# Kernel tuning notes

Hardware: AMD Instinct MI355X
Metric: run time of the kernel (lower is better)

## Reference

```python
import math
import jax, jax.numpy as jnp
from jax import lax

D_MODEL = 1024
BATCH = 2
SEQ = 8192
DEPTH = 1
DEC_BATCH = 4
DEC_SEQ = 8192

ATT_HEADS = 8
HEAD_DIM = 64
ATT_WIDTH = ATT_HEADS * HEAD_DIM
SSM_WIDTH = D_MODEL - ATT_WIDTH
SSM_GROUP_CH = 16
SSM_GROUPS = SSM_WIDTH // SSM_GROUP_CH
SSM_STATE = 64
MIX_WIDTH = ATT_WIDTH + SSM_WIDTH
IN_COLS = 3 * ATT_WIDTH + SSM_WIDTH
D_FF = 4 * D_MODEL
PLE_DIM = 256
NUM_BUCKETS = 32
REL_MAX_DISTANCE = 1024
DIL_WINDOWS = (128, 512, 2048)
DIL_RATES = (1, 4, 16)
DT_MIN = 0.001
DT_MAX = 0.1
RMS_EPS = 1e-6
NEG_INF = -1e30


def rms_norm(x, g):
    x32 = x.astype(jnp.float32)
    y = x32 * lax.rsqrt(jnp.mean(x32 * x32, axis=-1, keepdims=True) + RMS_EPS)
    return (y * g.astype(jnp.float32)).astype(x.dtype)


def t5_bucket(rel):
    half = NUM_BUCKETS // 2
    n = -rel
    ret = jnp.where(n < 0, half, 0)
    n = jnp.abs(n)
    max_exact = half // 2
    nf = jnp.maximum(n, 1).astype(jnp.float32)
    large = max_exact + (jnp.log(nf / max_exact) / math.log(REL_MAX_DISTANCE / max_exact)
                         * (half - max_exact)).astype(jnp.int32)
    large = jnp.minimum(large, half - 1)
    return ret + jnp.where(n < max_exact, n, large)


def dilated_branch(q, k, v, rel_bias, window, dilation):
    Bn, S, H, E = q.shape
    radius = window // (2 * dilation)
    blk = radius
    L = S // dilation
    nb = -(-L // blk)
    Lp = nb * blk

    def split(t):
        return t.reshape(Bn, L, dilation, H, E)

    qb = jnp.pad(split(q), ((0, 0), (0, Lp - L), (0, 0), (0, 0), (0, 0))).reshape(Bn, nb, blk, dilation, H, E)

    def windows(t):
        tp = jnp.pad(split(t), ((0, 0), (blk, Lp - L + blk), (0, 0), (0, 0), (0, 0)))
        tp = tp.reshape(Bn, nb + 2, blk, dilation, H, E)
        return jnp.concatenate([tp[:, :-2], tp[:, 1:-1], tp[:, 2:]], axis=2)

    kw = windows(k)
    vw = windows(v)
    offset = jnp.arange(3 * blk)[None, :] - blk - jnp.arange(blk)[:, None]
    key_m = (jnp.arange(nb)[:, None] - 1) * blk + jnp.arange(3 * blk)[None, :]
    mask = (jnp.abs(offset) <= radius)[None] & ((key_m >= 0) & (key_m < L))[:, None, :]
    bias = rel_bias[t5_bucket(offset * dilation)].astype(jnp.float32).transpose(2, 0, 1)
    s = jnp.einsum('bnqrhe,bnkrhe->bnrhqk', qb, kw) * (HEAD_DIM ** -0.5) + bias
    s = jnp.where(mask[None, :, None, None], s, NEG_INF)
    m = jnp.max(s, axis=-1, keepdims=True)
    pr = jnp.exp(s - m)
    den = jnp.sum(pr, axis=-1)
    o = jnp.einsum('bnrhqk,bnkrhe->bnqrhe', pr, vw) / den.transpose(0, 1, 4, 2, 3)[..., None]
    lse = (m[..., 0] + jnp.log(den)).transpose(0, 1, 4, 2, 3)
    o = o.reshape(Bn, Lp, dilation, H, E)[:, :L].reshape(Bn, S, H, E)
    lse = lse.reshape(Bn, Lp, dilation, H)[:, :L].reshape(Bn, S, H)
    return o, lse


def attention_mixer(q, k, v, rel_bias):
    Bn, S, _ = q.shape
    q = q.astype(jnp.float32).reshape(Bn, S, ATT_HEADS, HEAD_DIM)
    k = k.astype(jnp.float32).reshape(Bn, S, ATT_HEADS, HEAD_DIM)
    v = v.astype(jnp.float32).reshape(Bn, S, ATT_HEADS, HEAD_DIM)
    outs, lses = [], []
    for w, d in zip(DIL_WINDOWS, DIL_RATES):
        o, l = dilated_branch(q, k, v, rel_bias, w, d)
        outs.append(o)
        lses.append(l)
    wts = jax.nn.softmax(jnp.stack(lses, axis=0), axis=0)
    o = jnp.sum(wts[..., None] * jnp.stack(outs, axis=0), axis=0)
    return o.reshape(Bn, S, ATT_WIDTH)


def _complex_affine_combine(e1, e2):
    a1r, a1i, b1r, b1i = e1
    a2r, a2i, b2r, b2i = e2
    return (a2r * a1r - a2i * a1i,
            a2r * a1i + a2i * a1r,
            a2r * b1r - a2i * b1i + b2r,
            a2r * b1i + a2i * b1r + b2i)


def ssm_direction(u, a_re, a_im, log_dt, b_re, b_im, c_re, c_im, reverse):
    f32 = jnp.float32
    a_re = a_re.astype(f32)
    a_im = a_im.astype(f32)
    dt = jnp.exp(log_dt.astype(f32))[:, None]
    mag = jnp.exp(a_re * dt)
    ab_re = mag * jnp.cos(a_im * dt)
    ab_im = mag * jnp.sin(a_im * dt)
    inv = 1.0 / (a_re * a_re + a_im * a_im)
    f_re = ((ab_re - 1.0) * a_re + ab_im * a_im) * inv
    f_im = (ab_im * a_re - (ab_re - 1.0) * a_im) * inv
    b_re = b_re.astype(f32)
    b_im = b_im.astype(f32)
    bb_re = f_re[..., None] * b_re - f_im[..., None] * b_im
    bb_im = f_re[..., None] * b_im + f_im[..., None] * b_re
    bu_re = jnp.einsum('bsgh,gnh->bsgn', u, bb_re)
    bu_im = jnp.einsum('bsgh,gnh->bsgn', u, bb_im)
    elems = (jnp.broadcast_to(ab_re, bu_re.shape), jnp.broadcast_to(ab_im, bu_re.shape), bu_re, bu_im)
    _, _, h_re, h_im = lax.associative_scan(_complex_affine_combine, elems, reverse=reverse, axis=1)
    return (jnp.einsum('bsgn,ghn->bsgh', h_re, c_re.astype(f32))
            - jnp.einsum('bsgn,ghn->bsgh', h_im, c_im.astype(f32)))


def ssm_mixer(u, a_re, a_im, log_dt, b_re, b_im, c_re, c_im, d, w_glu, b_glu):
    Bn, S, _ = u.shape
    u32 = u.astype(jnp.float32).reshape(Bn, S, SSM_GROUPS, SSM_GROUP_CH)
    y = d.astype(jnp.float32) * u32
    for direction in range(2):
        y = y + ssm_direction(u32, a_re[direction], a_im[direction], log_dt[direction],
                              b_re[direction], b_im[direction], c_re[direction], c_im[direction],
                              reverse=(direction == 1))
    g = jax.nn.gelu(y.reshape(Bn, S, SSM_WIDTH))
    out = g * jax.nn.sigmoid(g @ w_glu.astype(jnp.float32) + b_glu.astype(jnp.float32))
    return out


def encoder_layer(h, p_i, rel_bias, g_mix, w_in, a_re, a_im, log_dt, b_re, b_im, c_re, c_im, d,
                  w_glu, b_glu, g_att_out, g_ssm_out, w_out, g_mlp, w_mlp1, w_mlp2,
                  g_ple, w_ple_gate, w_ple_proj):
    a = rms_norm(h, g_mix)
    z = a @ w_in
    q = z[..., :ATT_WIDTH]
    k = z[..., ATT_WIDTH:2 * ATT_WIDTH]
    v = z[..., 2 * ATT_WIDTH:3 * ATT_WIDTH]
    u = z[..., 3 * ATT_WIDTH:]
    att = attention_mixer(q, k, v, rel_bias).astype(h.dtype)
    ssm = ssm_mixer(u, a_re, a_im, log_dt, b_re, b_im, c_re, c_im, d, w_glu, b_glu).astype(h.dtype)
    mix = jnp.concatenate([rms_norm(att, g_att_out), rms_norm(ssm, g_ssm_out)], axis=-1)
    h = h + mix @ w_out
    f = rms_norm(h, g_mlp)
    h = h + jnp.square(jax.nn.relu(f @ w_mlp1)) @ w_mlp2
    e = rms_norm(h, g_ple)
    h = h + jax.nn.sigmoid(e @ w_ple_gate) * (p_i @ w_ple_proj)
    return h


def encoder_trunk(x, p, weights):
    (rel_bias, g_mix, w_in, ssm_a_re, ssm_a_im, ssm_log_dt, ssm_b_re, ssm_b_im, ssm_c_re, ssm_c_im,
     ssm_d, w_glu, b_glu, g_att_out, g_ssm_out, w_out, g_mlp, w_mlp1, w_mlp2, g_ple, w_ple_gate,
     w_ple_proj, g_final) = weights
    h = x
    for i in range(DEPTH):
        h = encoder_layer(h, p[i], rel_bias, g_mix[i], w_in[i], ssm_a_re[i], ssm_a_im[i], ssm_log_dt[i],
                          ssm_b_re[i], ssm_b_im[i], ssm_c_re[i], ssm_c_im[i], ssm_d[i], w_glu[i], b_glu[i],
                          g_att_out[i], g_ssm_out[i], w_out[i], g_mlp[i], w_mlp1[i], w_mlp2[i],
                          g_ple[i], w_ple_gate[i], w_ple_proj[i])
    return rms_norm(h, g_final)


def setup_inputs(seed: int = 0) -> dict:
    key = jax.random.key(seed)
    ks = jax.random.split(key, 32)
    f32 = jnp.float32

    def nrm(k, shape, s):
        return jax.random.normal(k, shape, f32) * s

    G, N, HC = SSM_GROUPS, SSM_STATE, SSM_GROUP_CH
    n_idx = jnp.arange(N, dtype=f32)
    return {
        'x_prompt': nrm(ks[0], (BATCH, SEQ, D_MODEL), 1.0),
        'x_sample': nrm(ks[1], (DEC_BATCH, DEC_SEQ, D_MODEL), 1.0),
        'p_prompt': nrm(ks[2], (DEPTH, BATCH, SEQ, PLE_DIM), 1.0),
        'p_sample': nrm(ks[3], (DEPTH, DEC_BATCH, DEC_SEQ, PLE_DIM), 1.0),
        'rel_bias': nrm(ks[4], (NUM_BUCKETS, ATT_HEADS), 0.5),
        'g_mix': 1.0 + nrm(ks[5], (DEPTH, D_MODEL), 0.02),
        'w_in': nrm(ks[6], (DEPTH, D_MODEL, IN_COLS), D_MODEL ** -0.5),
        'ssm_a_re': -0.5 + nrm(ks[7], (DEPTH, 2, G, N), 0.01),
        'ssm_a_im': math.pi * n_idx + nrm(ks[8], (DEPTH, 2, G, N), 0.01),
        'ssm_log_dt': jax.random.uniform(ks[9], (DEPTH, 2, G), f32, math.log(DT_MIN), math.log(DT_MAX)),
        'ssm_b_re': nrm(ks[10], (DEPTH, 2, G, N, HC), (2 * HC) ** -0.5),
        'ssm_b_im': nrm(ks[11], (DEPTH, 2, G, N, HC), (2 * HC) ** -0.5),
        'ssm_c_re': nrm(ks[12], (DEPTH, 2, G, HC, N), N ** -0.5),
        'ssm_c_im': nrm(ks[13], (DEPTH, 2, G, HC, N), N ** -0.5),
        'ssm_d': nrm(ks[14], (DEPTH, G, HC), 0.5),
        'w_glu': nrm(ks[15], (DEPTH, SSM_WIDTH, SSM_WIDTH), SSM_WIDTH ** -0.5),
        'b_glu': nrm(ks[16], (DEPTH, SSM_WIDTH), 0.02),
        'g_att_out': 1.0 + nrm(ks[17], (DEPTH, ATT_WIDTH), 0.02),
        'g_ssm_out': 1.0 + nrm(ks[18], (DEPTH, SSM_WIDTH), 0.02),
        'w_out': nrm(ks[19], (DEPTH, MIX_WIDTH, D_MODEL), MIX_WIDTH ** -0.5),
        'g_mlp': 1.0 + nrm(ks[20], (DEPTH, D_MODEL), 0.02),
        'w_mlp1': nrm(ks[21], (DEPTH, D_MODEL, D_FF), D_MODEL ** -0.5),
        'w_mlp2': nrm(ks[22], (DEPTH, D_FF, D_MODEL), D_FF ** -0.5),
        'g_ple': 1.0 + nrm(ks[23], (DEPTH, D_MODEL), 0.02),
        'w_ple_gate': nrm(ks[24], (DEPTH, D_MODEL, D_MODEL), D_MODEL ** -0.5),
        'w_ple_proj': nrm(ks[25], (DEPTH, PLE_DIM, D_MODEL), PLE_DIM ** -0.5),
        'g_final': 1.0 + nrm(ks[26], (D_MODEL,), 0.02),
    }


def reference(x_prompt, x_sample, p_prompt, p_sample, rel_bias, g_mix, w_in, ssm_a_re, ssm_a_im, ssm_log_dt,
              ssm_b_re, ssm_b_im, ssm_c_re, ssm_c_im, ssm_d, w_glu, b_glu, g_att_out, g_ssm_out, w_out,
              g_mlp, w_mlp1, w_mlp2, g_ple, w_ple_gate, w_ple_proj, g_final):
    weights = (rel_bias, g_mix, w_in, ssm_a_re, ssm_a_im, ssm_log_dt, ssm_b_re, ssm_b_im, ssm_c_re, ssm_c_im,
               ssm_d, w_glu, b_glu, g_att_out, g_ssm_out, w_out, g_mlp, w_mlp1, w_mlp2, g_ple, w_ple_gate,
               w_ple_proj, g_final)
    y_prompt = encoder_trunk(x_prompt, p_prompt, weights)
    y_sample = encoder_trunk(x_sample, p_sample, weights)
    return (y_prompt, y_sample)
```

## Files before the change

kernel.hip:

```cpp
#include <hip/hip_runtime.h>
#include <hip/hip_cooperative_groups.h>
namespace cg = cooperative_groups;
#include <cstdio>
#include <cstdint>
#include <cmath>

typedef unsigned short bf16_t;
typedef short bf16x8 __attribute__((ext_vector_type(8)));
typedef float f32x4 __attribute__((ext_vector_type(4)));
typedef unsigned u32x2 __attribute__((ext_vector_type(2)));
typedef unsigned u32x4 __attribute__((ext_vector_type(4)));

constexpr int NT = 49152, SEQ = 8192, NSEQ = 6, NPROMPT = 16384;
constexpr int D = 1024, DFF = 4096, PLE = 256, INC = 2048, AW = 512, SW = 512;
constexpr int NH = 8, HD = 64, NG = 32, GC = 16, NS = 64;
constexpr int TCH = 16, NCHT = NT / TCH  , NCHS = SEQ / TCH  ;
constexpr float EPS = 1e-6f;
constexpr float LOG2E = 1.4426950408889634f;
constexpr float C2 = 0.125f * LOG2E;

constexpr size_t MiB = 1u << 20;
constexpr size_t WS_BIAS = 0;
constexpr size_t WS_PW = 64 * 1024;
constexpr size_t WS_BB = 1 * MiB;
// ... 371 lines not shown
    const bf16_t* GB; const float* bglu; bf16_t* MIX; float* SSQS;
    __device__ __forceinline__ void operator()(AccT& acc, const pg8::Unit& u, int wr, int wc, int fr, int fq) const {
        EPI_ROWS( float sq = 0.f;
            EPI_COLS( f32x4 g0, g1; unpack8(*(const u32x4*)(GB + (size_t)row * SW + col), g0, g1); const f32x4 b0 = *(const f32x4*)(bglu + col), b1 = *(const f32x4*)(bglu + col + 4);
                f32x4 o0, o1; o0.x = g0.x * sigm(v0.x + b0.x); o0.y = g0.y * sigm(v0.y + b0.y); o0.z = g0.z * sigm(v0.z + b0.z); o0.w = g0.w * sigm(v0.w + b0.w);
                o1.x = g1.x * sigm(v1.x + b1.x); o1.y = g1.y * sigm(v1.y + b1.y); o1.z = g1.z * sigm(v1.z + b1.z); o1.w = g1.w * sigm(v1.w + b1.w);
                sq += sumsq4(o0) + sumsq4(o1); *(u32x4*)(MIX + (size_t)row * D + AW + col) = pack8(o0, o1); )
            sq = red_fq(sq); if (fq == 0) SSQS[(size_t)row * 8 + u.pn * 4 + wc] = sq; )
    }
};
struct EpiOut {
    static constexpr bool PERM = true, AFTER_DRAIN = false; __device__ static bool zero_after(const pg8::Unit& u) { return u.kh != 0; }
    const float *xp, *xs; const float *SSQA, *SSQS; bf16_t* H1B; float* SSQ1;
    __device__ __forceinline__ void operator()(AccT& acc, const pg8::Unit& u, int wr, int wc, int fr, int fq) const {
        if (u.kh == 0) {
            EPI_ROWS( const float rsa = 1.0f / sqrtf(sum8f(SSQA + (size_t)row * 8) * (1.0f / AW) + EPS), rss = 1.0f / sqrtf(sum8f(SSQS + (size_t)row * 8) * (1.0f / SW) + EPS); const float r = rsa / rss;
                EPI_COLS( v0 = v0 * r; v1 = v1 * r; ) )
        } else {
            EPI_ROWS( const float rss = 1.0f / sqrtf(sum8f(SSQS + (size_t)row * 8) * (1.0f / SW) + EPS); float sq = 0.f; const float* xr = xrow(xp, xs, row, D);
                EPI_COLS( const f32x4 o0 = *(const f32x4*)(xr + col) + v0 * rss, o1 = *(const f32x4*)(xr + col + 4) + v1 * rss;
                    sq += sumsq4(o0) + sumsq4(o1); *(u32x4*)(H1B + (size_t)row * D + col) = pack8(o0, o1); )
                sq = red_fq(sq); if (fq == 0) SSQ1[(size_t)row * 16 + u.pn * 4 + wc] = sq; )
        }
    }
};
struct EpiMlp1 {
    static constexpr bool PERM = true, AFTER_DRAIN = false; __device__ static bool zero_after(const pg8::Unit&) { return true; }
    const float* SSQ1; bf16_t* HID;
    __device__ __forceinline__ void operator()(AccT& acc, const pg8::Unit& u, int wr, int wc, int fr, int fq) const {
        EPI_ROWS( const float rs = 1.0f / sqrtf(sum16f(SSQ1 + (size_t)row * 16) * (1.0f / D) + EPS);
            EPI_COLS( f32x4 a = v0 * rs, b = v1 * rs; a.x = fmaxf(a.x, 0.f); a.y = fmaxf(a.y, 0.f); a.z = fmaxf(a.z, 0.f); a.w = fmaxf(a.w, 0.f); b.x = fmaxf(b.x, 0.f); b.y = fmaxf(b.y, 0.f); b.z = fmaxf(b.z, 0.f); b.w = fmaxf(b.w, 0.f);
                *(u32x4*)(HID + (size_t)row * DFF + col) = pack8(a * a, b * b); ) )
    }
};
struct EpiMlp2 {
    static constexpr bool PERM = true, AFTER_DRAIN = false; __device__ static bool zero_after(const pg8::Unit&) { return true; }
    const bf16_t* H1B; bf16_t* H2B; float* SSQ2;
    __device__ __forceinline__ void operator()(AccT& acc, const pg8::Unit& u, int wr, int wc, int fr, int fq) const {
        EPI_ROWS( float sq = 0.f;
            EPI_COLS( f32x4 h0, h1; unpack8(*(const u32x4*)(H1B + (size_t)row * D + col), h0, h1); const f32x4 o0 = h0 + v0, o1 = h1 + v1;
                sq += sumsq4(o0) + sumsq4(o1); *(u32x4*)(H2B + (size_t)row * D + col) = pack8(o0, o1); )
            sq = red_fq(sq); if (fq == 0) SSQ2[(size_t)row * 16 + u.pn * 4 + wc] = sq; )
    }
};
struct EpiPP {
    static constexpr bool PERM = true, AFTER_DRAIN = false; __device__ static bool zero_after(const pg8::Unit&) { return true; }
    bf16_t* PP;
    __device__ __forceinline__ void operator()(AccT& acc, const pg8::Unit& u, int wr, int wc, int fr, int fq) const {
        EPI_ROWS( EPI_COLS( *(u32x4*)(PP + (size_t)row * D + col) = pack8(v0, v1); ) )
    }
};
struct EpiGate {
    static constexpr bool PERM = true, AFTER_DRAIN = false; __device__ static bool zero_after(const pg8::Unit&) { return true; }
    const float* SSQ2; const bf16_t* H2B; const bf16_t* PP; float* H3F;
    __device__ __forceinline__ void operator()(AccT& acc, const pg8::Unit& u, int wr, int wc, int fr, int fq) const {
        EPI_ROWS( const float rs = 1.0f / sqrtf(sum16f(SSQ2 + (size_t)row * 16) * (1.0f / D) + EPS);
            EPI_COLS( f32x4 h0, h1, p0, p1; unpack8(*(const u32x4*)(H2B + (size_t)row * D + col), h0, h1); unpack8(*(const u32x4*)(PP + (size_t)row * D + col), p0, p1);
                f32x4 o0, o1; o0.x = h0.x + sigm(v0.x * rs) * p0.x; o0.y = h0.y + sigm(v0.y * rs) * p0.y; o0.z = h0.z + sigm(v0.z * rs) * p0.z; o0.w = h0.w + sigm(v0.w * rs) * p0.w;
                o1.x = h1.x + sigm(v1.x * rs) * p1.x; o1.y = h1.y + sigm(v1.y * rs) * p1.y; o1.z = h1.z + sigm(v1.z * rs) * p1.z; o1.w = h1.w + sigm(v1.w * rs) * p1.w;
                *(f32x4*)(H3F + (size_t)row * D + col) = o0; *(f32x4*)(H3F + (size_t)row * D + col + 4) = o1; ) )
    }
};

__device__ __forceinline__ void ph_final(const float* __restrict__ H3F, const float* __restrict__ gf, float* __restrict__ out) {
    const int tidf = tid_fresh(), lane = tidf & 63;
    for (int row = blockIdx.x * 8 + (tidf >> 6); row < NT; row += gridDim.x * 8) {
        const f32x4* xr = (const f32x4*)(H3F + (size_t)row * D) + lane;
        float s = 0.f; f32x4 v[4];
#pragma unroll
        for (int j = 0; j < 4; ++j) { v[j] = xr[64 * j]; s += v[j].x * v[j].x + v[j].y * v[j].y + v[j].z * v[j].z + v[j].w * v[j].w; }
        s = wave_sum(s); const float rs = 1.0f / sqrtf(s * (1.0f / D) + EPS);
        f32x4* o = (f32x4*)(out + (size_t)row * D) + lane; const f32x4* g4 = (const f32x4*)gf + lane;
#pragma unroll
        for (int j = 0; j < 4; ++j) o[64 * j] = v[j] * rs * g4[64 * j];
    }
}


typedef float f32x16 __attribute__((ext_vector_type(16)));
typedef short v4i16_t __attribute__((ext_vector_type(4)));
typedef float f32x2_t __attribute__((ext_vector_type(2))); typedef __bf16 bf16x2_t __attribute__((ext_vector_type(2)));
__device__ __forceinline__ unsigned cvtpk_s(float lo, float hi) { f32x2_t v = {lo, hi}; bf16x2_t b = __builtin_convertvector(v, bf16x2_t); return __builtin_bit_cast(unsigned, b); }
constexpr int ATT_CT_BYTES = 3 * 5 * 4 * 64 * 16;
constexpr int ATT_V_OFF = ATT_CT_BYTES, ATT_V_BYTES = 4096, ATT_LDS = ATT_V_OFF + 8 * ATT_V_BYTES;
__device__ __forceinline__ void ph_attn(PG8_LAS unsigned char* lds, const bf16_t* __restrict__ QB, const bf16_t* __restrict__ KB, const bf16_t* __restrict__ VB, const float* __restrict__ bias,
                                        bf16_t* MIX, float* AM, float* AL, float* __restrict__ SSQA) {
    const int tid = tid_fresh(), lane = tid & 63, wid = __builtin_amdgcn_readfirstlane(tid >> 6), q = lane & 31, hi = lane >> 5;
    PG8_LAS unsigned char* vt = lds + ATT_V_OFF + wid * ATT_V_BYTES;
    const int vrow = lane >> 3, vch = lane & 7;
    PG8_LAS unsigned char* vwr = vt + (vch >> 2) * 2048 + vrow * 64 + (vch & 3) * 16;
    PG8_LAS unsigned char* vrd = vt + (4 * hi + ((lane & 15) >> 2)) * 64 + (16 * ((lane >> 4) & 1) + 4 * (lane & 3)) * 2;
    int last_h = -1;
    for (int it = blockIdx.x; it < NH * NSEQ * 16; it += gridDim.x) {
        const int h = it & 7, sw = it >> 3, sq_ = sw >> 4, w = sw & 15;
        if (h != last_h) {
            __syncthreads();
            for (int e = tid; e < 3 * 5 * 4 * 64 * 4; e += NTHR) {
                const int el = e & 3, ln = (e >> 2) & 63, rq = (e >> 8) & 3, tb = e >> 10, ti = tb % 5, b = tb / 5;
                const int r16 = 4 * rq + el, kv = (r16 & 3) + 8 * (r16 >> 2) + 4 * (ln >> 5), off = 32 * (ti - 2) + kv - (ln & 31);
                ((PG8_LAS float*)lds)[e] = (off >= -64 && off <= 64) ? bias[(b * NH + h) * 129 + off + 64] : -1e30f;
            }
            __syncthreads(); last_h = h;
        }
        const int p0 = w * 512; const size_t seqbase = (size_t)sq_ * SEQ;
#pragma unroll 1
        for (int b = 0; b < 3; ++b) {
            const int dsh = 2 * b, L = SEQ >> dsh;
#pragma unroll 1
            for (int tq = 0; tq < 2; ++tq) {
                const int ti = wid + 8 * tq;
                int r, m0;
                if (b == 0) { r = 0; m0 = p0 + 32 * ti; } else if (b == 1) { r = ti & 3; m0 = (p0 >> 2) + 32 * (ti >> 2); } else { r = ti; m0 = p0 >> 4; }
                const size_t qtok = seqbase + ((size_t)(m0 + q) << dsh) + r;
                bf16x8 qf[4];
#pragma unroll
                for (int s4 = 0; s4 < 4; ++s4) qf[s4] = *(const bf16x8*)(QB + qtok * AW + h * HD + 16 * s4 + 8 * hi);
                float m_run = -1e30f, l_part = 0.f; f32x16 o0, o1;
#pragma unroll
                for (int e = 0; e < 16; ++e) { o0[e] = 0.f; o1[e] = 0.f; }
                bf16x8 kf[4]; u32x4 vr[4];
#define ATT_LOADKV(KT) do { const int mk0_ = m0 + 32 * (KT); const int mkc_ = (mk0_ >= 0 && mk0_ < L) ? mk0_ : m0; \
                    const bf16_t* kp_ = KB + (seqbase + ((size_t)(mkc_ + q) << dsh) + r) * AW + h * HD + 8 * hi; \
                    _Pragma("unroll") for (int s4 = 0; s4 < 4; ++s4) kf[s4] = *(const bf16x8*)(kp_ + 16 * s4); \
                    _Pragma("unroll") for (int j4 = 0; j4 < 4; ++j4) vr[j4] = *(const u32x4*)(VB + (seqbase + ((size_t)(mkc_ + 8 * j4 + vrow) << dsh) + r) * AW + h * HD + 8 * vch); } while (0)
#pragma unroll 1
                for (int i = 0; i < 5; ++i) {
                    const int kt = (i == 0) ? 0 : ((i & 1) ? -((i + 1) >> 1) : (i >> 1));
                    const int mk0 = m0 + 32 * kt; const bool valid = (mk0 >= 0) && (mk0 < L);
                    ATT_LOADKV(kt);
                    f32x16 acc;
                    { const PG8_LAS f32x4* cp = (const PG8_LAS f32x4*)(lds + ((b * 5 + kt + 2) * 4) * 1024 + lane * 16);
#pragma unroll
                      for (int rq = 0; rq < 4; ++rq) { const f32x4 c4 = cp[rq * 64]; acc[4 * rq] = c4.x; acc[4 * rq + 1] = c4.y; acc[4 * rq + 2] = c4.z; acc[4 * rq + 3] = c4.w; } }
#pragma unroll
                    for (int s4 = 0; s4 < 4; ++s4) acc = __builtin_amdgcn_mfma_f32_32x32x16_bf16(kf[s4], qf[s4], acc, 0, 0, 0);
                    if (!valid) {
#pragma unroll
                        for (int e = 0; e < 16; ++e) acc[e] = -1e30f;
                    }
#pragma unroll
                    for (int j4 = 0; j4 < 4; ++j4) *(PG8_LAS u32x4*)(vwr + j4 * 512) = vr[j4];
                    float tm = acc[0];
#pragma unroll
                    for (int e = 1; e < 16; ++e) tm = fmaxf(tm, acc[e]);
                    tm = fmaxf(tm, __shfl_xor(tm, 32));
                    const float mn = fmaxf(m_run, tm), sc = exp2f(m_run - mn); m_run = mn;
                    float rs = 0.f;
#pragma unroll
                    for (int e = 0; e < 16; ++e) { acc[e] = exp2f(acc[e] - mn); rs += acc[e]; }
                    l_part = l_part * sc + rs;
#pragma unroll
                    for (int e = 0; e < 16; ++e) { o0[e] *= sc; o1[e] *= sc; }
                    u32x4 pw0, pw1;
                    pw0.x = cvtpk_s(acc[0], acc[1]); pw0.y = cvtpk_s(acc[2], acc[3]); pw0.z = cvtpk_s(acc[4], acc[5]); pw0.w = cvtpk_s(acc[6], acc[7]);
                    pw1.x = cvtpk_s(acc[8], acc[9]); pw1.y = cvtpk_s(acc[10], acc[11]); pw1.z = cvtpk_s(acc[12], acc[13]); pw1.w = cvtpk_s(acc[14], acc[15]);
                    const bf16x8 pb0 = __builtin_bit_cast(bf16x8, pw0), pb1 = __builtin_bit_cast(bf16x8, pw1);
                    asm volatile("s_waitcnt lgkmcnt(0)" ::: "memory");
#define ATT_VTR(off) __builtin_amdgcn_ds_read_tr16_b64_v4i16((PG8_LAS v4i16_t*)(vrd + (off)))
#define ATT_VF(lo4, hi4) (bf16x8){lo4[0], lo4[1], lo4[2], lo4[3], hi4[0], hi4[1], hi4[2], hi4[3]}
                    { const v4i16_t a0 = ATT_VTR(0), a1 = ATT_VTR(512), a2 = ATT_VTR(1024), a3 = ATT_VTR(1536);
                      const v4i16_t c0 = ATT_VTR(2048), c1 = ATT_VTR(2048 + 512), c2 = ATT_VTR(2048 + 1024), c3 = ATT_VTR(2048 + 1536);
                      o0 = __builtin_amdgcn_mfma_f32_32x32x16_bf16(ATT_VF(a0, a1), pb0, o0, 0, 0, 0);
                      o0 = __builtin_amdgcn_mfma_f32_32x32x16_bf16(ATT_VF(a2, a3), pb1, o0, 0, 0, 0);
                      o1 = __builtin_amdgcn_mfma_f32_32x32x16_bf16(ATT_VF(c0, c1), pb0, o1, 0, 0, 0);
                      o1 = __builtin_amdgcn_mfma_f32_32x32x16_bf16(ATT_VF(c2, c3), pb1, o1, 0, 0, 0); }
                    asm volatile("s_waitcnt lgkmcnt(0)" ::: "memory");
                }
                const float l_b = l_part + __shfl_xor(l_part, 32);
                float fa = 0.f, fc, mm = m_run, ln = l_b;
                if (b > 0) { const float pm = AM[qtok * NH + h], pl = AL[qtok * NH + h]; mm = fmaxf(pm, m_run); fa = pl * exp2f(pm - mm); fc = exp2f(m_run - mm); ln = fa + l_b * fc; }
                else fc = 1.f;
                const float inv = 1.0f / ln; fa *= inv; fc *= inv;
                bf16_t* op = MIX + qtok * D + h * HD + 4 * hi;
                float ssq = 0.f;
#pragma unroll
                for (int dt = 0; dt < 2; ++dt)
#pragma unroll
                    for (int rq = 0; rq < 4; ++rq) {
                        f32x4 v;
                        if (dt == 0) v = (f32x4){o0[4 * rq], o0[4 * rq + 1], o0[4 * rq + 2], o0[4 * rq + 3]}; else v = (f32x4){o1[4 * rq], o1[4 * rq + 1], o1[4 * rq + 2], o1[4 * rq + 3]};
                        v = v * fc;
                        bf16_t* pp_ = op + 32 * dt + 8 * rq;
                        if (b > 0) { const u32x2 pw = *(const u32x2*)pp_; v = v + (f32x4){bflo(pw.x), bfhi(pw.x), bflo(pw.y), bfhi(pw.y)} * fa; }
                        ssq += sumsq4(v);
                        u32x2 w2; w2.x = cvtpk_s(v.x, v.y); w2.y = cvtpk_s(v.z, v.w); *(u32x2*)pp_ = w2;
                    }
                if (b < 2) { if (hi == 0) { AM[qtok * NH + h] = mm; AL[qtok * NH + h] = ln; } }
                else { ssq += __shfl_xor(ssq, 32); if (hi == 0) SSQA[qtok * NH + h] = ssq; }
            }
            __syncthreads();
        }
    }
#undef ATT_LOADKV
#undef ATT_VTR
#undef ATT_VF
}

__device__ __forceinline__ void ph_scan(const bf16_t* __restrict__ SB, const float* __restrict__ PW, bf16_t* __restrict__ UH) {
    for (size_t ii = GTID; ii < (size_t)NSEQ * NG * 2 * NS; ii += GSIZE) {
        const int i = (int)ii;
        const int n = i % NS, dir = (i / NS) % 2, g = (i / (2 * NS)) % NG, s = i / (2 * NS * NG);
        const float* pw = PW + ((size_t)((g * 2 + dir) * NS + n) * 17 + 16) * 2;
        const float ar = pw[0], ai = pw[1];
        float hr = 0.f, hi = 0.f;
        const size_t base = (size_t)g * NCHT + (size_t)s * NCHS; const int colo = dir * 128 + 2 * n;
        for (int t = 0; t < NCHS; ++t) {
            const int c = dir == 0 ? t : NCHS - 1 - t;
            *(unsigned*)(UH + (base + c) * 512 + 256 + colo) = pk2(hr, hi);
            const unsigned w = *(const unsigned*)(SB + (base + c) * 256 + colo);
            const float sr = bflo(w), si = bfhi(w);
            const float nr = ar * hr - ai * hi + sr, ni = ar * hi + ai * hr + si;
            hr = nr; hi = ni;
        }
    }
}


constexpr int LDS_BYTES = 147456;
struct Args { const float* in[27]; float* out; unsigned char* ws; };
template <class Epi>
__device__ __forceinline__ void run_gemm(PG8_LAS unsigned char* lds, const bf16_t* A, int lda, const bf16_t* Bt, int ldb, int M, int N, int K, int khb, int split, int bdiv, const Epi& E) {
    pg8::Gemm g{A, Bt, lda, ldb, K, khb}; pg8::Order S; S.init(M, N, (int)gridDim.x, (int)blockIdx.x, split, bdiv);
    pg8::gemm_phase<Epi, pg8::Order, true, true>(lds, g, S, E);
}
__global__ void __launch_bounds__(NTHR, 2) mega(Args a) {
    extern __shared__ __attribute__((aligned(16))) unsigned char lds_raw[];
    PG8_LAS unsigned char* lds = (PG8_LAS unsigned char*)lds_raw;
    cg::grid_group grid = cg::this_grid();
    const float *xp = a.in[0], *xs = a.in[1], *pp = a.in[2], *ps = a.in[3], *rel_bias = a.in[4], *g_mix = a.in[5], *w_in = a.in[6];
    const float *a_re = a.in[7], *a_im = a.in[8], *log_dt = a.in[9], *b_re = a.in[10], *b_im = a.in[11], *c_re = a.in[12], *c_im = a.in[13], *ssm_d = a.in[14];
    const float *w_glu = a.in[15], *b_glu = a.in[16], *g_att = a.in[17], *g_ssm = a.in[18], *w_out = a.in[19], *g_mlp = a.in[20], *w_mlp1 = a.in[21], *w_mlp2 = a.in[22];
    const float *g_ple = a.in[23], *w_gate = a.in[24], *w_proj = a.in[25], *g_final = a.in[26];
    unsigned char* ws = a.ws; unsigned char* dob = (unsigned char*)a.out;
    float* BIAS = (float*)(ws + WS_BIAS); float* PW = (float*)(ws + WS_PW); float* BBt = (float*)(ws + WS_BB); float* KT = (float*)(ws + WS_KT);
    float *RS0 = (float*)(ws + WS_RS0), *SSQA = (float*)(ws + WS_SSQA), *SSQS = (float*)(ws + WS_SSQS), *SSQ1 = (float*)(ws + WS_SSQ1), *SSQ2 = (float*)(ws + WS_SSQ2);
    bf16_t *WGT = (bf16_t*)(ws + WS_WGT), *WPT = (bf16_t*)(ws + WS_WPT);
    bf16_t *W1T = (bf16_t*)(dob + DO_W1T), *W2T = (bf16_t*)(dob + DO_W2T), *PB = (bf16_t*)(dob + DO_PB);
    bf16_t *WINT = (bf16_t*)(dob + DO_WINT), *WOUTT = (bf16_t*)(dob + DO_WOUTT), *WGLUT = (bf16_t*)(dob + DO_WGLUT), *WST = (bf16_t*)(dob + DO_WST), *WYT = (bf16_t*)(dob + DO_WYT);
    bf16_t *SB = (bf16_t*)(dob + DO_SB), *QB = (bf16_t*)(ws + WS_QB), *KB = (bf16_t*)(ws + WS_KB), *VB = (bf16_t*)(ws + WS_VB), *UH = (bf16_t*)(ws + WS_UH);
    bf16_t *MIX = (bf16_t*)(ws + WS_MIX), *GB = (bf16_t*)(ws + WS_GB), *HID = (bf16_t*)(ws + WS_HID), *PP = (bf16_t*)(ws + WS_PP);
    float* H3F = (float*)(ws + WS_H3F);
    bf16_t *XB = (bf16_t*)(dob + DO_XB), *H1B = (bf16_t*)(ws + WS_HB), *H2B = (bf16_t*)(ws + WS_HB);
#ifndef PROBE_MASK
#define PROBE_MASK 0
#endif
#define PHASE(id) _Pragma("unroll 1") for (int rep_ = 0; rep_ < (((PROBE_MASK) >> (id)) & 1) + 1; ++rep_)
    PHASE(0) {
        ph_prep_wt(lds, w_in, D, INC, g_mix, g_mix, D, WINT, D, AW, C2);
        ph_prep_wt(lds, w_glu, SW, SW, nullptr, nullptr, SW, WGLUT, SW, 0, 1.f);
        ph_prep_wt(lds, w_out, D, D, g_att, g_ssm, AW, WOUTT, D, 0, 1.f);
        ph_prep_wt(lds, w_mlp1, D, DFF, g_mlp, g_mlp, D, W1T, D, 0, 1.f);
        ph_prep_wt(lds, w_mlp2, DFF, D, nullptr, nullptr, DFF, W2T, DFF, 0, 1.f);
        ph_prep_wt(lds, w_gate, D, D, g_ple, g_ple, D, WGT, D, 0, 1.f);
        ph_prep_wt(lds, w_proj, PLE, D, nullptr, nullptr, PLE, WPT, PLE, 0, 1.f);
        ph_prep_bias(rel_bias, BIAS);
        ph_ssm_tab(a_re, a_im, log_dt, b_re, b_im, PW, BBt);
        ph_rows_x(xp, xs, XB, RS0);
        ph_cvt_p(pp, ps, PB);
        grid.sync();
    }
    PHASE(1) {
        ph_ssm_ws(PW, BBt, WST);
        ph_ssm_kt(PW, BBt, c_re, c_im, KT);
        ph_ssm_wy_carry(PW, c_re, c_im, WYT);
        run_gemm(lds, XB, D, WINT, D, NT, INC, D, 0, 0, 0, EpiIn{RS0, QB, KB, VB, UH});
        grid.sync();
    }
    PHASE(2) {
        ph_ssm_wy_fill(KT, ssm_d, WYT);
        ph_attn(lds, QB, KB, VB, BIAS, MIX, (float*)(ws + WS_AM), (float*)(ws + WS_AL), SSQA);
    }
    PHASE(3) {
        run_gemm(lds, UH, 512, WST, 256, NG * NCHT, 256, 256, 0, 0, NCHT / 256, EpiS{SB});
        grid.sync();
    }
    PHASE(4) {
        ph_scan(SB, PW, UH);
        grid.sync();
    }
    PHASE(5) {
        run_gemm(lds, UH, 512, WYT, 512, NG * NCHT, 256, 512, 0, 0, NCHT / 256, EpiY{GB});
        grid.sync();
    }
    PHASE(6) {
        run_gemm(lds, GB, SW, WGLUT, SW, NT, SW, SW, 0, 0, 0, EpiGlu{GB, b_glu, MIX, SSQS});
        grid.sync();
    }
    PHASE(7) {
        run_gemm(lds, MIX, D, WOUTT, D, NT, D, AW, AW * 2, 1, 0, EpiOut{xp, xs, SSQA, SSQS, H1B, SSQ1});
        grid.sync();
    }
    PHASE(8) {
        run_gemm(lds, H1B, D, W1T, D, NT, DFF, D, 0, 0, 0, EpiMlp1{SSQ1, HID});
        grid.sync();
    }
    PHASE(9) {
        run_gemm(lds, HID, DFF, W2T, DFF, NT, D, DFF, 0, 0, 0, EpiMlp2{H1B, H2B, SSQ2});
        grid.sync();
    }
    PHASE(10) {
        run_gemm(lds, PB, PLE, WPT, PLE, NT, D, PLE, 0, 0, 0, EpiPP{PP});
        grid.sync();
    }
    PHASE(11) {
        run_gemm(lds, H2B, D, WGT, D, NT, D, D, 0, 0, 0, EpiGate{SSQ2, H2B, PP, H3F});
        grid.sync();
    }
    PHASE(12) {
        ph_final(H3F, g_final, a.out);
    }
}

extern "C" void kernel_launch(void* const* d_in, const int* in_sizes, int n_in, void* d_out, int out_size, void* d_ws, size_t ws_size, hipStream_t stream) {
    static int grid_blocks = 0;
    if (n_in != 27 || ws_size < WS_END || out_size != NT * D) { fprintf(stderr, "kernel_launch: unexpected sizes n_in %d ws %zu out %d\n", n_in, ws_size, out_size); return; }
    if (!grid_blocks) {
        int dev = 0, cus = 0, per_cu = 0;
        (void)hipGetDevice(&dev);
        (void)hipDeviceGetAttribute(&cus, hipDeviceAttributeMultiprocessorCount, dev);
        if (hipFuncSetAttribute((const void*)mega, hipFuncAttributeMaxDynamicSharedMemorySize, LDS_BYTES) != hipSuccess) { fprintf(stderr, "kernel_launch: hipFuncSetAttribute failed\n"); return; }
        (void)hipOccupancyMaxActiveBlocksPerMultiprocessor(&per_cu, mega, NTHR, LDS_BYTES);
        if (per_cu < 1) { fprintf(stderr, "kernel_launch: occupancy query says %d blocks per CU\n", per_cu); return; }
        grid_blocks = cus;
    }
    Args a{};
    for (int i = 0; i < 27; ++i) a.in[i] = (const float*)d_in[i];
    a.out = (float*)d_out; a.ws = (unsigned char*)d_ws;
    void* args[] = {&a};
    hipError_t e = hipLaunchCooperativeKernel((void*)mega, dim3(grid_blocks), dim3(NTHR), args, LDS_BYTES, stream);
    if (e != hipSuccess) fprintf(stderr, "cooperative launch failed: %s (grid %d)\n", hipGetErrorString(e), grid_blocks);
}
```

Measured before the change: 2.299 ms.

## Split attention by dilation, stage K through LDS, parallelise scan, use XCD barrier

Result: faster. 2.044 ms (-11.1%).

```diff
diff --git a/kernel.hip b/kernel.hip
--- a/kernel.hip
+++ b/kernel.hip
@@ -477,17 +477,23 @@
 typedef float f32x2_t __attribute__((ext_vector_type(2))); typedef __bf16 bf16x2_t __attribute__((ext_vector_type(2)));
 __device__ __forceinline__ unsigned cvtpk_s(float lo, float hi) { f32x2_t v = {lo, hi}; bf16x2_t b = __builtin_convertvector(v, bf16x2_t); return __builtin_bit_cast(unsigned, b); }
 constexpr int ATT_CT_BYTES = 3 * 5 * 4 * 64 * 16;
-constexpr int ATT_V_OFF = ATT_CT_BYTES, ATT_V_BYTES = 4096, ATT_LDS = ATT_V_OFF + 8 * ATT_V_BYTES;
+constexpr int ATT_KV_OFF = ATT_CT_BYTES, ATT_KV_BYTES = 8192, ATT_LDS = ATT_KV_OFF + 8 * ATT_KV_BYTES;
+static_assert(ATT_LDS <= 131072, "attention LDS fits the stage ring region");
+template <int MODE>
 __device__ __forceinline__ void ph_attn(PG8_LAS unsigned char* lds, const bf16_t* __restrict__ QB, const bf16_t* __restrict__ KB, const bf16_t* __restrict__ VB, const float* __restrict__ bias,
                                         bf16_t* MIX, float* AM, float* AL, float* __restrict__ SSQA) {
     const int tid = tid_fresh(), lane = tid & 63, wid = __builtin_amdgcn_readfirstlane(tid >> 6), q = lane & 31, hi = lane >> 5;
-    PG8_LAS unsigned char* vt = lds + ATT_V_OFF + wid * ATT_V_BYTES;
+    PG8_LAS unsigned char* ktile = lds + ATT_KV_OFF + wid * ATT_KV_BYTES;
+    PG8_LAS unsigned char* vt = ktile + 4096;
     const int vrow = lane >> 3, vch = lane & 7;
+    PG8_LAS unsigned char* kwr = ktile + vrow * 128 + ((vch ^ vrow) * 16);
     PG8_LAS unsigned char* vwr = vt + (vch >> 2) * 2048 + vrow * 64 + (vch & 3) * 16;
+    const PG8_LAS unsigned char* krd = ktile + q * 128;
+    const int kx = q & 7;
     PG8_LAS unsigned char* vrd = vt + (4 * hi + ((lane & 15) >> 2)) * 64 + (16 * ((lane >> 4) & 1) + 4 * (lane & 3)) * 2;
     int last_h = -1;
-    for (int it = blockIdx.x; it < NH * NSEQ * 16; it += gridDim.x) {
-        const int h = it & 7, sw = it >> 3, sq_ = sw >> 4, w = sw & 15;
+    for (int it = blockIdx.x; it < NH * NSEQ * 32; it += gridDim.x) {
+        const int h = it & 7, sw = it >> 3, sq_ = sw >> 5, w = (MODE == 0) ? (sw & 31) : ((sw & 31) >> 1), half = sw & 1;
         if (h != last_h) {
             __syncthreads();
             for (int e = tid; e < 3 * 5 * 4 * 64 * 4; e += NTHR) {
@@ -497,15 +503,14 @@
             }
             __syncthreads(); last_h = h;
         }
-        const int p0 = w * 512; const size_t seqbase = (size_t)sq_ * SEQ;
+        const int p0 = (MODE == 0) ? w * 256 : w * 512; const size_t seqbase = (size_t)sq_ * SEQ;
 #pragma unroll 1
-        for (int b = 0; b < 3; ++b) {
+        for (int b = (MODE == 0 ? 0 : 2); b < (MODE == 0 ? 2 : 3); ++b) {
             const int dsh = 2 * b, L = SEQ >> dsh;
-#pragma unroll 1
-            for (int tq = 0; tq < 2; ++tq) {
-                const int ti = wid + 8 * tq;
+            const PG8_LAS unsigned char* ctb = lds + b * (5 * 4096) + lane * 16;
+            {
                 int r, m0;
-                if (b == 0) { r = 0; m0 = p0 + 32 * ti; } else if (b == 1) { r = ti & 3; m0 = (p0 >> 2) + 32 * (ti >> 2); } else { r = ti; m0 = p0 >> 4; }
+                if (b == 0) { r = 0; m0 = p0 + 32 * wid; } else if (b == 1) { r = wid & 3; m0 = (p0 >> 2) + 32 * (wid >> 2); } else { r = 8 * half + wid; m0 = p0 >> 4; }
                 const size_t qtok = seqbase + ((size_t)(m0 + q) << dsh) + r;
                 bf16x8 qf[4];
 #pragma unroll
@@ -513,57 +518,54 @@
                 float m_run = -1e30f, l_part = 0.f; f32x16 o0, o1;
 #pragma unroll
                 for (int e = 0; e < 16; ++e) { o0[e] = 0.f; o1[e] = 0.f; }
-                bf16x8 kf[4]; u32x4 vr[4];
-#define ATT_LOADKV(KT) do { const int mk0_ = m0 + 32 * (KT); const int mkc_ = (mk0_ >= 0 && mk0_ < L) ? mk0_ : m0; \
-                    const bf16_t* kp_ = KB + (seqbase + ((size_t)(mkc_ + q) << dsh) + r) * AW + h * HD + 8 * hi; \
-                    _Pragma("unroll") for (int s4 = 0; s4 < 4; ++s4) kf[s4] = *(const bf16x8*)(kp_ + 16 * s4); \
-                    _Pragma("unroll") for (int j4 = 0; j4 < 4; ++j4) vr[j4] = *(const u32x4*)(VB + (seqbase + ((size_t)(mkc_ + 8 * j4 + vrow) << dsh) + r) * AW + h * HD + 8 * vch); } while (0)
-#pragma unroll 1
-                for (int i = 0; i < 5; ++i) {
-                    const int kt = (i == 0) ? 0 : ((i & 1) ? -((i + 1) >> 1) : (i >> 1));
-                    const int mk0 = m0 + 32 * kt; const bool valid = (mk0 >= 0) && (mk0 < L);
-                    ATT_LOADKV(kt);
-                    f32x16 acc;
-                    { const PG8_LAS f32x4* cp = (const PG8_LAS f32x4*)(lds + ((b * 5 + kt + 2) * 4) * 1024 + lane * 16);
-#pragma unroll
-                      for (int rq = 0; rq < 4; ++rq) { const f32x4 c4 = cp[rq * 64]; acc[4 * rq] = c4.x; acc[4 * rq + 1] = c4.y; acc[4 * rq + 2] = c4.z; acc[4 * rq + 3] = c4.w; } }
-#pragma unroll
-                    for (int s4 = 0; s4 < 4; ++s4) acc = __builtin_amdgcn_mfma_f32_32x32x16_bf16(kf[s4], qf[s4], acc, 0, 0, 0);
-                    if (!valid) {
-#pragma unroll
-                        for (int e = 0; e < 16; ++e) acc[e] = -1e30f;
-                    }
-#pragma unroll
-                    for (int j4 = 0; j4 < 4; ++j4) *(PG8_LAS u32x4*)(vwr + j4 * 512) = vr[j4];
-                    float tm = acc[0];
-#pragma unroll
-                    for (int e = 1; e < 16; ++e) tm = fmaxf(tm, acc[e]);
-                    tm = fmaxf(tm, __shfl_xor(tm, 32));
-                    const float mn = fmaxf(m_run, tm), sc = exp2f(m_run - mn); m_run = mn;
-                    float rs = 0.f;
-#pragma unroll
-                    for (int e = 0; e < 16; ++e) { acc[e] = exp2f(acc[e] - mn); rs += acc[e]; }
-                    l_part = l_part * sc + rs;
-#pragma unroll
-                    for (int e = 0; e < 16; ++e) { o0[e] *= sc; o1[e] *= sc; }
-                    u32x4 pw0, pw1;
-                    pw0.x = cvtpk_s(acc[0], acc[1]); pw0.y = cvtpk_s(acc[2], acc[3]); pw0.z = cvtpk_s(acc[4], acc[5]); pw0.w = cvtpk_s(acc[6], acc[7]);
-                    pw1.x = cvtpk_s(acc[8], acc[9]); pw1.y = cvtpk_s(acc[10], acc[11]); pw1.z = cvtpk_s(acc[12], acc[13]); pw1.w = cvtpk_s(acc[14], acc[15]);
-                    const bf16x8 pb0 = __builtin_bit_cast(bf16x8, pw0), pb1 = __builtin_bit_cast(bf16x8, pw1);
-                    asm volatile("s_waitcnt lgkmcnt(0)" ::: "memory");
+                u32x4 kr[2][4], vr[2][4];
+                const size_t rstep = ((size_t)8 << dsh) * AW;
+#define ATT_ISSUE(KT, SET) do { const int mk0_ = m0 + 32 * (KT); const int mkc_ = (mk0_ >= 0 && mk0_ < L) ? mk0_ : m0; \
+                    const size_t rb_ = (seqbase + ((size_t)(mkc_ + vrow) << dsh) + r) * AW + h * HD + 8 * vch; \
+                    _Pragma("unroll") for (int j4 = 0; j4 < 4; ++j4) { kr[SET][j4] = *(const u32x4*)(KB + rb_ + j4 * rstep); vr[SET][j4] = *(const u32x4*)(VB + rb_ + j4 * rstep); } } while (0)
 #define ATT_VTR(off) __builtin_amdgcn_ds_read_tr16_b64_v4i16((PG8_LAS v4i16_t*)(vrd + (off)))
 #define ATT_VF(lo4, hi4) (bf16x8){lo4[0], lo4[1], lo4[2], lo4[3], hi4[0], hi4[1], hi4[2], hi4[3]}
-                    { const v4i16_t a0 = ATT_VTR(0), a1 = ATT_VTR(512), a2 = ATT_VTR(1024), a3 = ATT_VTR(1536);
-                      const v4i16_t c0 = ATT_VTR(2048), c1 = ATT_VTR(2048 + 512), c2 = ATT_VTR(2048 + 1024), c3 = ATT_VTR(2048 + 1536);
-                      o0 = __builtin_amdgcn_mfma_f32_32x32x16_bf16(ATT_VF(a0, a1), pb0, o0, 0, 0, 0);
-                      o0 = __builtin_amdgcn_mfma_f32_32x32x16_bf16(ATT_VF(a2, a3), pb1, o0, 0, 0, 0);
-                      o1 = __builtin_amdgcn_mfma_f32_32x32x16_bf16(ATT_VF(c0, c1), pb0, o1, 0, 0, 0);
-                      o1 = __builtin_amdgcn_mfma_f32_32x32x16_bf16(ATT_VF(c2, c3), pb1, o1, 0, 0, 0); }
-                    asm volatile("s_waitcnt lgkmcnt(0)" ::: "memory");
-                }
+#define ATT_STEP(I, KT, NEXTKT, HASNEXT) do { \
+                    if (HASNEXT) ATT_ISSUE(NEXTKT, ((I) + 1) & 1); \
+                    const int mk0 = m0 + 32 * (KT); const bool valid = (mk0 >= 0) && (mk0 < L); \
+                    _Pragma("unroll") for (int j4 = 0; j4 < 4; ++j4) { *(PG8_LAS u32x4*)(kwr + j4 * 1024) = kr[(I) & 1][j4]; *(PG8_LAS u32x4*)(vwr + j4 * 512) = vr[(I) & 1][j4]; } \
+                    f32x16 acc; \
+                    { const PG8_LAS f32x4* cp = (const PG8_LAS f32x4*)(ctb + ((KT) + 2) * 4096); \
+                      _Pragma("unroll") for (int rq = 0; rq < 4; ++rq) { const f32x4 c4 = cp[rq * 64]; acc[4 * rq] = c4.x; acc[4 * rq + 1] = c4.y; acc[4 * rq + 2] = c4.z; acc[4 * rq + 3] = c4.w; } } \
+                    asm volatile("s_waitcnt lgkmcnt(0)" ::: "memory"); \
+                    { bf16x8 kf[4]; \
+                      _Pragma("unroll") for (int s4 = 0; s4 < 4; ++s4) kf[s4] = *(const PG8_LAS bf16x8*)(krd + (((2 * s4 + hi) ^ kx) * 16)); \
+                      _Pragma("unroll") for (int s4 = 0; s4 < 4; ++s4) acc = __builtin_amdgcn_mfma_f32_32x32x16_bf16(kf[s4], qf[s4], acc, 0, 0, 0); } \
+                    if (!valid) { _Pragma("unroll") for (int e = 0; e < 16; ++e) acc[e] = -1e30f; } \
+                    float tm = fmaxf(acc[0], acc[1]); \
+                    _Pragma("unroll") for (int e = 2; e < 16; ++e) tm = fmaxf(tm, acc[e]); \
+                    tm = fmaxf(tm, __shfl_xor(tm, 32)); \
+                    const float mn = fmaxf(m_run, tm), sc = __builtin_amdgcn_exp2f(m_run - mn); m_run = mn; \
+                    float rs = 0.f; \
+                    _Pragma("unroll") for (int e = 0; e < 16; ++e) { acc[e] = __builtin_amdgcn_exp2f(acc[e] - mn); rs += acc[e]; } \
+                    l_part = l_part * sc + rs; \
+                    _Pragma("unroll") for (int e = 0; e < 16; ++e) { o0[e] *= sc; o1[e] *= sc; } \
+                    u32x4 pw0, pw1; \
+                    pw0.x = cvtpk_s(acc[0], acc[1]); pw0.y = cvtpk_s(acc[2], acc[3]); pw0.z = cvtpk_s(acc[4], acc[5]); pw0.w = cvtpk_s(acc[6], acc[7]); \
+                    pw1.x = cvtpk_s(acc[8], acc[9]); pw1.y = cvtpk_s(acc[10], acc[11]); pw1.z = cvtpk_s(acc[12], acc[13]); pw1.w = cvtpk_s(acc[14], acc[15]); \
+                    const bf16x8 pb0 = __builtin_bit_cast(bf16x8, pw0), pb1 = __builtin_bit_cast(bf16x8, pw1); \
+                    { const v4i16_t a0 = ATT_VTR(0), a1 = ATT_VTR(512), a2 = ATT_VTR(1024), a3 = ATT_VTR(1536); \
+                      const v4i16_t c0 = ATT_VTR(2048), c1 = ATT_VTR(2048 + 512), c2 = ATT_VTR(2048 + 1024), c3 = ATT_VTR(2048 + 1536); \
+                      o0 = __builtin_amdgcn_mfma_f32_32x32x16_bf16(ATT_VF(a0, a1), pb0, o0, 0, 0, 0); \
+                      o0 = __builtin_amdgcn_mfma_f32_32x32x16_bf16(ATT_VF(a2, a3), pb1, o0, 0, 0, 0); \
+                      o1 = __builtin_amdgcn_mfma_f32_32x32x16_bf16(ATT_VF(c0, c1), pb0, o1, 0, 0, 0); \
+                      o1 = __builtin_amdgcn_mfma_f32_32x32x16_bf16(ATT_VF(c2, c3), pb1, o1, 0, 0, 0); } \
+                    asm volatile("s_waitcnt lgkmcnt(0)" ::: "memory"); \
+                } while (0)
+                ATT_ISSUE(0, 0);
+                ATT_STEP(0, 0, -1, true);
+                ATT_STEP(1, -1, 1, true);
+                ATT_STEP(2, 1, -2, true);
+                ATT_STEP(3, -2, 2, true);
+                ATT_STEP(4, 2, 0, false);
                 const float l_b = l_part + __shfl_xor(l_part, 32);
                 float fa = 0.f, fc, mm = m_run, ln = l_b;
-                if (b > 0) { const float pm = AM[qtok * NH + h], pl = AL[qtok * NH + h]; mm = fmaxf(pm, m_run); fa = pl * exp2f(pm - mm); fc = exp2f(m_run - mm); ln = fa + l_b * fc; }
+                if (b > 0) { const float pm = AM[qtok * NH + h], pl = AL[qtok * NH + h]; mm = fmaxf(pm, m_run); fa = pl * __builtin_amdgcn_exp2f(pm - mm); fc = __builtin_amdgcn_exp2f(m_run - mm); ln = fa + l_b * fc; }
                 else fc = 1.f;
                 const float inv = 1.0f / ln; fa *= inv; fc *= inv;
                 bf16_t* op = MIX + qtok * D + h * HD + 4 * hi;
@@ -586,31 +588,113 @@
             __syncthreads();
         }
     }
-#undef ATT_LOADKV
+#undef ATT_ISSUE
+#undef ATT_STEP
 #undef ATT_VTR
 #undef ATT_VF
 }
 
-__device__ __forceinline__ void ph_scan(const bf16_t* __restrict__ SB, const float* __restrict__ PW, bf16_t* __restrict__ UH) {
-    for (size_t ii = GTID; ii < (size_t)NSEQ * NG * 2 * NS; ii += GSIZE) {
-        const int i = (int)ii;
-        const int n = i % NS, dir = (i / NS) % 2, g = (i / (2 * NS)) % NG, s = i / (2 * NS * NG);
+__device__ __forceinline__ void ph_scan(PG8_LAS unsigned char* lds, const bf16_t* __restrict__ SB, const float* __restrict__ PW, bf16_t* __restrict__ UH) {
+    const int tid = tid_fresh(), seg = tid >> 5, nl = tid & 31;
+    PG8_LAS float* ex = (PG8_LAS float*)lds;
+    for (int it = blockIdx.x; it < NSEQ * NG * 2 * 2; it += gridDim.x) {
+        const int nh = it & 1, dir = (it >> 1) & 1, g = (it >> 2) % NG, s = it / (4 * NG), n = nh * 32 + nl;
         const float* pw = PW + ((size_t)((g * 2 + dir) * NS + n) * 17 + 16) * 2;
         const float ar = pw[0], ai = pw[1];
+        const size_t base = (size_t)g * NCHT + (size_t)s * NCHS; const int colo = dir * 128 + 2 * n;
+        const int t0 = seg * 32;
+        const int c0 = dir == 0 ? t0 : NCHS - 1 - t0; const long cstep = dir == 0 ? 1 : -1;
+        const bf16_t* sp = SB + (base + c0) * 256 + colo; const long sstride = cstep * 256;
         float hr = 0.f, hi = 0.f;
-        const size_t base = (size_t)g * NCHT + (size_t)s * NCHS; const int colo = dir * 128 + 2 * n;
-        for (int t = 0; t < NCHS; ++t) {
-            const int c = dir == 0 ? t : NCHS - 1 - t;
-            *(unsigned*)(UH + (base + c) * 512 + 256 + colo) = pk2(hr, hi);
-            const unsigned w = *(const unsigned*)(SB + (base + c) * 256 + colo);
-            const float sr = bflo(w), si = bfhi(w);
-            const float nr = ar * hr - ai * hi + sr, ni = ar * hi + ai * hr + si;
-            hr = nr; hi = ni;
+#pragma unroll 8
+        for (int i = 0; i < 32; ++i) { const unsigned wv = *(const unsigned*)sp; sp += sstride; const float sr = bflo(wv), si = bfhi(wv); const float nr = ar * hr - ai * hi + sr, ni = ar * hi + ai * hr + si; hr = nr; hi = ni; }
+        __syncthreads();
+        ex[(seg * 32 + nl) * 2] = hr; ex[(seg * 32 + nl) * 2 + 1] = hi;
+        float sr_ = ar, si_ = ai;
+#pragma unroll
+        for (int i = 0; i < 5; ++i) { const float tr = sr_ * sr_ - si_ * si_, ti = 2.f * sr_ * si_; sr_ = tr; si_ = ti; }
+        __syncthreads();
+        float cr = 0.f, ci = 0.f;
+        for (int j = 0; j < seg; ++j) { const float er = ex[(j * 32 + nl) * 2], ei = ex[(j * 32 + nl) * 2 + 1]; const float nr = sr_ * cr - si_ * ci + er, ni = sr_ * ci + si_ * cr + ei; cr = nr; ci = ni; }
+        hr = cr; hi = ci;
+        sp = SB + (base + c0) * 256 + colo; bf16_t* up = UH + (base + c0) * 512 + 256 + colo; const long ustride = cstep * 512;
+#pragma unroll 8
+        for (int i = 0; i < 32; ++i) { const unsigned wv = *(const unsigned*)sp; sp += sstride;
+            *(unsigned*)up = pk2(hr, hi); up += ustride;
+            const float sr = bflo(wv), si = bfhi(wv); const float nr = ar * hr - ai * hi + sr, ni = ar * hi + ai * hr + si; hr = nr; hi = ni; }
+    }
+    __syncthreads();
+}
+
+
+#define LAS __attribute__((address_space(3)))
+#define XB_TMO      128
+#define XB_XCNT(j)  (256  + 64 * (j))
+#define XB_XSUB(j)  (1280 + 64 * (j))
+#define XB_XGEN(j)  (2304 + 64 * (j))
+#define XB_TOP      3328
+#define XB_TOPGEN   3392
+#define XCD_BAR_WORDS 3456
+#define XB_SPIN_CAP (1u << 18)
+
+__device__ __forceinline__ unsigned xb_ld(unsigned* p)              { return __hip_atomic_load(p, __ATOMIC_RELAXED, __HIP_MEMORY_SCOPE_AGENT); }
+__device__ __forceinline__ unsigned xb_add(unsigned* p, unsigned v) { return __hip_atomic_fetch_add(p, v, __ATOMIC_RELAXED, __HIP_MEMORY_SCOPE_AGENT); }
+__device__ __forceinline__ unsigned xb_xcc_id() { return (unsigned)__builtin_amdgcn_s_getreg((3 << 11) | 20) & 0xFu; }
+#define XB_SPIN(cond, bar) do { unsigned _sp = 0; while (cond) { __builtin_amdgcn_s_sleep(1); \
+    if ((++_sp & 255u) == 0u) { if (xb_ld(&(bar)[XB_TMO])) break; if (_sp > XB_SPIN_CAP) { atomicAdd(&(bar)[XB_TMO], 1u); break; } } } } while (0)
+
+struct XcdBarrier {
+    unsigned* bar; unsigned x;
+    volatile LAS unsigned* st;
+};
+
+__device__ __forceinline__ XcdBarrier xcd_barrier_post(unsigned* bar, volatile LAS unsigned* st) {
+    XcdBarrier b; b.bar = bar; b.x = xb_xcc_id(); b.st = st;
+    if (threadIdx.x == 0) (void)xb_add(&bar[XB_XCNT(b.x)], 1u);
+    return b;
+}
+__device__ __forceinline__ void xcd_barrier_complete(unsigned* bar, unsigned x, unsigned& nloc, unsigned& nx) {
+    const unsigned G = gridDim.x * gridDim.y * gridDim.z;
+    unsigned sum, cnt, mine, sp = 0u;
+    for (;;) {
+        sum = 0u; cnt = 0u; mine = 0u;
+#pragma unroll
+        for (unsigned j = 0; j < 16; ++j) { const unsigned c = xb_ld(&bar[XB_XCNT(j)]); sum += c; cnt += (c > 0u) ? 1u : 0u; mine = (j == x) ? c : mine; }
+        if (sum == G) break;
+        __builtin_amdgcn_s_sleep(1);
+        if ((++sp & 255u) == 0u) { if (xb_ld(&bar[XB_TMO])) break; if (sp > XB_SPIN_CAP) { atomicAdd(&bar[XB_TMO], 1u); break; } }
+    }
+    nloc = mine > 0u ? mine : 1u; nx = cnt > 0u ? cnt : 1u;
+}
+
+__device__ __forceinline__ void xcd_barrier(const XcdBarrier& b) {
+    asm volatile("s_waitcnt vmcnt(0)" ::: "memory");
+    __syncthreads();
+    if (threadIdx.x == 0) {
+        unsigned* bar = b.bar;
+        __builtin_amdgcn_s_waitcnt(0);
+        unsigned nloc = b.st[0], nx = b.st[1];
+        if (nloc == 0u) { xcd_barrier_complete(bar, b.x, nloc, nx); b.st[0] = nloc; b.st[1] = nx; }
+        const unsigned old = xb_add(&bar[XB_XSUB(b.x)], 1u);
+        const unsigned gen = old / nloc;
+        if (old + 1u == (gen + 1u) * nloc) {
+            __builtin_amdgcn_fence(__ATOMIC_RELEASE, "agent");
+            asm volatile("s_waitcnt vmcnt(0)" ::: "memory");
+            const unsigned og = xb_add(&bar[XB_TOP], 1u);
+            const unsigned tg = og / nx;
+            if (og + 1u == (tg + 1u) * nx) xb_add(&bar[XB_TOPGEN], 1u);
+            else XB_SPIN(xb_ld(&bar[XB_TOPGEN]) == tg, bar);
+            __builtin_amdgcn_fence(__ATOMIC_ACQUIRE, "agent");
+            xb_add(&bar[XB_XGEN(b.x)], 1u);
+            asm volatile("s_waitcnt vmcnt(0)" ::: "memory");
+        } else {
+            XB_SPIN(xb_ld(&bar[XB_XGEN(b.x)]) == gen, bar);
+            __builtin_amdgcn_fence(__ATOMIC_ACQUIRE, "agent");
+            asm volatile("s_waitcnt vmcnt(0)" ::: "memory");
         }
     }
-}
-
-
+    __syncthreads();
+}
 constexpr int LDS_BYTES = 147456;
 struct Args { const float* in[27]; float* out; unsigned char* ws; };
 template <class Epi>
@@ -622,6 +706,11 @@
     extern __shared__ __attribute__((aligned(16))) unsigned char lds_raw[];
     PG8_LAS unsigned char* lds = (PG8_LAS unsigned char*)lds_raw;
     cg::grid_group grid = cg::this_grid();
+    unsigned* xbar = (unsigned*)(a.ws + WS_CTL);
+    volatile LAS unsigned* xst = (volatile LAS unsigned*)(lds + 131072);
+    if (threadIdx.x < 2) xst[threadIdx.x] = 0u;
+    if (blockIdx.x == 0) for (int i_ = threadIdx.x; i_ < XCD_BAR_WORDS; i_ += NTHR) xbar[i_] = 0u;
+    __syncthreads();
     const float *xp = a.in[0], *xs = a.in[1], *pp = a.in[2], *ps = a.in[3], *rel_bias = a.in[4], *g_mix = a.in[5], *w_in = a.in[6];
     const float *a_re = a.in[7], *a_im = a.in[8], *log_dt = a.in[9], *b_re = a.in[10], *b_im = a.in[11], *c_re = a.in[12], *c_im = a.in[13], *ssm_d = a.in[14];
     const float *w_glu = a.in[15], *b_glu = a.in[16], *g_att = a.in[17], *g_ssm = a.in[18], *w_out = a.in[19], *g_mlp = a.in[20], *w_mlp1 = a.in[21], *w_mlp2 = a.in[22];
@@ -654,52 +743,54 @@
         ph_cvt_p(pp, ps, PB);
         grid.sync();
     }
+    const XcdBarrier xb = xcd_barrier_post(xbar, xst);
     PHASE(1) {
         ph_ssm_ws(PW, BBt, WST);
         ph_ssm_kt(PW, BBt, c_re, c_im, KT);
         ph_ssm_wy_carry(PW, c_re, c_im, WYT);
         run_gemm(lds, XB, D, WINT, D, NT, INC, D, 0, 0, 0, EpiIn{RS0, QB, KB, VB, UH});
-        grid.sync();
+        xcd_barrier(xb);
     }
     PHASE(2) {
         ph_ssm_wy_fill(KT, ssm_d, WYT);
-        ph_attn(lds, QB, KB, VB, BIAS, MIX, (float*)(ws + WS_AM), (float*)(ws + WS_AL), SSQA);
+        ph_attn<0>(lds, QB, KB, VB, BIAS, MIX, (float*)(ws + WS_AM), (float*)(ws + WS_AL), SSQA);
     }
     PHASE(3) {
         run_gemm(lds, UH, 512, WST, 256, NG * NCHT, 256, 256, 0, 0, NCHT / 256, EpiS{SB});
-        grid.sync();
+        xcd_barrier(xb);
     }
     PHASE(4) {
-        ph_scan(SB, PW, UH);
-        grid.sync();
+        ph_scan(lds, SB, PW, UH);
+        ph_attn<1>(lds, QB, KB, VB, BIAS, MIX, (float*)(ws + WS_AM), (float*)(ws + WS_AL), SSQA);
+        xcd_barrier(xb);
     }
     PHASE(5) {
         run_gemm(lds, UH, 512, WYT, 512, NG * NCHT, 256, 512, 0, 0, NCHT / 256, EpiY{GB});
-        grid.sync();
+        xcd_barrier(xb);
     }
     PHASE(6) {
         run_gemm(lds, GB, SW, WGLUT, SW, NT, SW, SW, 0, 0, 0, EpiGlu{GB, b_glu, MIX, SSQS});
-        grid.sync();
+        xcd_barrier(xb);
     }
     PHASE(7) {
         run_gemm(lds, MIX, D, WOUTT, D, NT, D, AW, AW * 2, 1, 0, EpiOut{xp, xs, SSQA, SSQS, H1B, SSQ1});
-        grid.sync();
+        xcd_barrier(xb);
     }
     PHASE(8) {
         run_gemm(lds, H1B, D, W1T, D, NT, DFF, D, 0, 0, 0, EpiMlp1{SSQ1, HID});
-        grid.sync();
+        xcd_barrier(xb);
     }
     PHASE(9) {
         run_gemm(lds, HID, DFF, W2T, DFF, NT, D, DFF, 0, 0, 0, EpiMlp2{H1B, H2B, SSQ2});
-        grid.sync();
+        xcd_barrier(xb);
     }
     PHASE(10) {
         run_gemm(lds, PB, PLE, WPT, PLE, NT, D, PLE, 0, 0, 0, EpiPP{PP});
-        grid.sync();
+        xcd_barrier(xb);
     }
     PHASE(11) {
         run_gemm(lds, H2B, D, WGT, D, NT, D, D, 0, 0, 0, EpiGate{SSQ2, H2B, PP, H3F});
-        grid.sync();
+        xcd_barrier(xb);
     }
     PHASE(12) {
         ph_final(H3F, g_final, a.out);
```
